# Kernel tuning notes

Hardware: AMD Instinct MI355X
Metric: run time of the kernel (lower is better)

The kernel has to match this reference:

```python
import jax, jax.numpy as jnp
from jax import lax

D_MODEL = 2048
BATCH = 4
SEQ = 2048
DEPTH = 1
DEC_BATCH = 128
DEC_SEQ = 1

BR_W = D_MODEL // 2
N_BRANCH = 3
GMLP_GROUPS = 4
CHUNK = 128
LRU_BLOCKS = 8
LRU_BLOCK = BR_W // LRU_BLOCKS
CONV_W = 4
LRU_C = 8.0
N_MEM = 256
XA_HEADS = 4
XA_HEAD_DIM = BR_W // XA_HEADS
D_FF = 5632
IN_COLS = 5 * BR_W + N_BRANCH * D_MODEL
LN_EPS = 1e-5
ALPHA = (2.0 * DEPTH) ** 0.25
BETA = (8.0 * DEPTH) ** -0.25


def layer_norm(x, g, b):
    xf = x.astype(jnp.float32)
    mu = jnp.mean(xf, axis=-1, keepdims=True)
    var = jnp.mean(jnp.square(xf - mu), axis=-1, keepdims=True)
    return ((xf - mu) * lax.rsqrt(var + LN_EPS) * g.astype(jnp.float32) + b.astype(jnp.float32)).astype(x.dtype)


def swiglu_ffn(x, w_gu, w_down):
    g, u = jnp.split(x @ w_gu, 2, axis=-1)
    return (jax.nn.silu(g) * u) @ w_down


def chunk_spatial_gate(u, v, w_s, b_s):
    bsz, t, c = v.shape
    cl = min(t, CHUNK)
    pad = (-t) % cl
    vp = jnp.pad(v, ((0, 0), (0, pad), (0, 0)))
    nc = (t + pad) // cl
    vc = vp.reshape(bsz, nc, cl, GMLP_GROUPS, c // GMLP_GROUPS)
    mask = jnp.tril(jnp.ones((cl, cl), dtype=bool))
    w = jnp.where(mask, w_s[:, :cl, :cl], jnp.zeros((), w_s.dtype))
    s = jnp.einsum('gts,bnsgc->bntgc', w, vc) + b_s[:, :cl].T[None, None, :, :, None]
    s = s.reshape(bsz, nc * cl, c)[:, :t]
    return u * s


def causal_conv(x, buf, w, b):
    t = x.shape[1]
    xp = jnp.concatenate([buf.astype(x.dtype), x], axis=1)
    out = b
    for k in range(CONV_W):
        out = out + xp[:, k:k + t] * w[k]
    return out, xp[:, -(CONV_W - 1):]


def rg_lru(x, h0, w_a, b_a, w_x, b_x, lam):
    bsz, t, c = x.shape
    xb = x.reshape(bsz, t, LRU_BLOCKS, LRU_BLOCK)
    r = jax.nn.sigmoid((jnp.einsum('btki,kij->btkj', xb, w_a).reshape(bsz, t, c) + b_a).astype(jnp.float32))
    i = jax.nn.sigmoid((jnp.einsum('btki,kij->btkj', xb, w_x).reshape(bsz, t, c) + b_x).astype(jnp.float32))
    log_a = -LRU_C * r * jax.nn.softplus(-lam.astype(jnp.float32))
    a = jnp.exp(log_a)
    bterm = jnp.sqrt(-jnp.expm1(2.0 * log_a)) * (i * x.astype(jnp.float32))
    bterm = bterm.at[:, 0].add(a[:, 0] * h0.astype(jnp.float32))

    def combine(p, q):
        a1, b1 = p
        a2, b2 = q
        return a1 * a2, a2 * b1 + b2

    _, h = lax.associative_scan(combine, (a, bterm), axis=1)
    return h.astype(x.dtype), h[:, -1].astype(x.dtype)


def cross_attention(q, k, v):
    s = jnp.einsum('bthd,bmhd->bhtm', q, k).astype(jnp.float32) * (XA_HEAD_DIM ** -0.5)
    p = jax.nn.softmax(s, axis=-1).astype(v.dtype)
    return jnp.einsum('bhtm,bmhd->bthd', p, v)


def memory_kv(mem, g, b, w_kv):
    bsz = mem.shape[0]
    k, v = jnp.split(layer_norm(mem, g, b) @ w_kv, 2, axis=-1)
    return (k.reshape(bsz, N_MEM, XA_HEADS, XA_HEAD_DIM), v.reshape(bsz, N_MEM, XA_HEADS, XA_HEAD_DIM))


def token_mixer(x, mem_k, mem_v, conv_buf, h0, p):
    bsz, t, _ = x.shape
    z = x @ p['w_in']
    u, v, rx, rg, q, gl = jnp.split(z, [BR_W, 2 * BR_W, 3 * BR_W, 4 * BR_W, 5 * BR_W], axis=-1)
    u = jax.nn.gelu(u)
    v = layer_norm(jax.nn.gelu(v), p['gmlp_ln_g'], p['gmlp_ln_b'])
    y_gmlp = chunk_spatial_gate(u, v, p['gmlp_w_s'], p['gmlp_b_s'])
    xc, new_buf = causal_conv(rx, conv_buf, p['conv_w'], p['conv_b'])
    h, h_last = rg_lru(xc, h0, p['lru_w_a'], p['lru_b_a'], p['lru_w_x'], p['lru_b_x'], p['lru_lambda'])
    y_lru = jax.nn.gelu(rg) * h
    y_xa = cross_attention(q.reshape(bsz, t, XA_HEADS, XA_HEAD_DIM), mem_k, mem_v).reshape(bsz, t, BR_W)
    ys = jnp.stack([y_gmlp, y_lru, y_xa], axis=2)
    proj = jnp.einsum('btkc,kcd->btkd', ys, p['w_branch'])
    gates = jax.nn.sigmoid(gl.reshape(bsz, t, N_BRANCH, D_MODEL) + p['gate_b'])
    merged = jnp.einsum('btkd,btkd->btd', gates, proj)
    return merged @ p['w_out'], v, new_buf, h_last


def decoder_layer(x, mem_k, mem_v, conv_buf, h0, p):
    x = layer_norm(ALPHA * x + 0.5 * swiglu_ffn(x, p['ffn1_w_gu'], p['ffn1_w_down']), p['ln1_g'], p['ln1_b'])
    m, v_rows, new_buf, h_last = token_mixer(x, mem_k, mem_v, conv_buf, h0, p)
    x = layer_norm(ALPHA * x + m, p['ln2_g'], p['ln2_b'])
    x = layer_norm(ALPHA * x + 0.5 * swiglu_ffn(x, p['ffn2_w_gu'], p['ffn2_w_down']), p['ln3_g'], p['ln3_b'])
    return x, v_rows, new_buf, h_last


def _nrm(key, shape, scale):
    return scale * jax.random.normal(key, shape, jnp.float32)


def _gain(key, shape):
    return 1.0 + _nrm(key, shape, 0.02)


def setup_inputs(seed: int = 0) -> dict:
    key = jax.random.key(seed)
    ks = list(jax.random.split(key, 48))
    L, D = DEPTH, D_MODEL
    x_prompt = _nrm(ks[0], (BATCH, SEQ, D), 1.0)
    x_sample = _nrm(ks[1], (DEC_BATCH, DEC_SEQ, D), 1.0)
    mem_prompt = _nrm(ks[2], (BATCH, N_MEM, D), 1.0)
    cache_mem_k = _nrm(ks[3], (L, DEC_BATCH, N_MEM, XA_HEADS, XA_HEAD_DIM), 1.0)
    cache_mem_v = _nrm(ks[4], (L, DEC_BATCH, N_MEM, XA_HEADS, XA_HEAD_DIM), BETA)
    state_conv = _nrm(ks[5], (L, DEC_BATCH, CONV_W - 1, BR_W), 1.0)
    state_lru_h = _nrm(ks[6], (L, DEC_BATCH, BR_W), 0.5)
    ffn1_w_gu = _nrm(ks[7], (L, D, 2 * D_FF), BETA * D ** -0.5)
    ffn1_w_down = _nrm(ks[8], (L, D_FF, D), BETA * D_FF ** -0.5)
    ln1_g = _gain(ks[9], (L, D))
    ln1_b = _nrm(ks[10], (L, D), 0.02)
    w_in = _nrm(ks[11], (L, D, IN_COLS), D ** -0.5)
    gate_b = _nrm(ks[12], (L, N_BRANCH, D), 0.1)
    gmlp_ln_g = _gain(ks[13], (L, BR_W))
    gmlp_ln_b = _nrm(ks[14], (L, BR_W), 0.02)
    gmlp_w_s = _nrm(ks[15], (L, GMLP_GROUPS, CHUNK, CHUNK), CHUNK ** -0.5)
    gmlp_b_s = 1.0 + _nrm(ks[16], (L, GMLP_GROUPS, CHUNK), 0.1)
    conv_w = _nrm(ks[17], (L, CONV_W, BR_W), CONV_W ** -0.5)
    conv_b = _nrm(ks[18], (L, BR_W), 0.02)
    lru_w_a = _nrm(ks[19], (L, LRU_BLOCKS, LRU_BLOCK, LRU_BLOCK), LRU_BLOCK ** -0.5)
    lru_b_a = _nrm(ks[20], (L, BR_W), 0.02)
    lru_w_x = _nrm(ks[21], (L, LRU_BLOCKS, LRU_BLOCK, LRU_BLOCK), LRU_BLOCK ** -0.5)
    lru_b_x = _nrm(ks[22], (L, BR_W), 0.02)
    a_c = jax.random.uniform(ks[23], (L, BR_W), jnp.float32, 0.9, 0.999)
    a_base = a_c ** (1.0 / LRU_C)
    lru_lambda = jnp.log(a_base) - jnp.log1p(-a_base)
    mem_ln_g = _gain(ks[24], (L, D))
    mem_ln_b = _nrm(ks[25], (L, D), 0.02)
    w_mem_kv = jnp.concatenate([_nrm(ks[26], (L, D, BR_W), D ** -0.5),
                                _nrm(ks[27], (L, D, BR_W), BETA * D ** -0.5)], axis=-1)
    w_branch = _nrm(ks[28], (L, N_BRANCH, BR_W, D), BETA * BR_W ** -0.5)
    w_out = _nrm(ks[29], (L, D, D), BETA * D ** -0.5)
    ln2_g = _gain(ks[30], (L, D))
    ln2_b = _nrm(ks[31], (L, D), 0.02)
    ffn2_w_gu = _nrm(ks[32], (L, D, 2 * D_FF), BETA * D ** -0.5)
    ffn2_w_down = _nrm(ks[33], (L, D_FF, D), BETA * D_FF ** -0.5)
    ln3_g = _gain(ks[34], (L, D))
    ln3_b = _nrm(ks[35], (L, D), 0.02)
    return {'x_prompt': x_prompt, 'x_sample': x_sample, 'mem_prompt': mem_prompt,
            'cache_mem_k': cache_mem_k, 'cache_mem_v': cache_mem_v,
            'state_conv': state_conv, 'state_lru_h': state_lru_h,
            'ffn1_w_gu': ffn1_w_gu, 'ffn1_w_down': ffn1_w_down, 'ln1_g': ln1_g, 'ln1_b': ln1_b,
            'w_in': w_in, 'gate_b': gate_b, 'gmlp_ln_g': gmlp_ln_g, 'gmlp_ln_b': gmlp_ln_b,
            'gmlp_w_s': gmlp_w_s, 'gmlp_b_s': gmlp_b_s, 'conv_w': conv_w, 'conv_b': conv_b,
            'lru_w_a': lru_w_a, 'lru_b_a': lru_b_a, 'lru_w_x': lru_w_x, 'lru_b_x': lru_b_x,
            'lru_lambda': lru_lambda, 'mem_ln_g': mem_ln_g, 'mem_ln_b': mem_ln_b, 'w_mem_kv': w_mem_kv,
            'w_branch': w_branch, 'w_out': w_out, 'ln2_g': ln2_g, 'ln2_b': ln2_b,
            'ffn2_w_gu': ffn2_w_gu, 'ffn2_w_down': ffn2_w_down, 'ln3_g': ln3_g, 'ln3_b': ln3_b}


def reference(x_prompt, x_sample, mem_prompt, cache_mem_k, cache_mem_v, state_conv, state_lru_h,
              ffn1_w_gu, ffn1_w_down, ln1_g, ln1_b, w_in, gate_b, gmlp_ln_g, gmlp_ln_b, gmlp_w_s, gmlp_b_s,
              conv_w, conv_b, lru_w_a, lru_b_a, lru_w_x, lru_b_x, lru_lambda, mem_ln_g, mem_ln_b, w_mem_kv,
              w_branch, w_out, ln2_g, ln2_b, ffn2_w_gu, ffn2_w_down, ln3_g, ln3_b):
    xp, xs = x_prompt, x_sample
    bsz_p = x_prompt.shape[0]
    mk_p, mv_p, cb_p, hh_p, cb_s, hh_s, vr_s = [], [], [], [], [], [], []
    for l in range(DEPTH):
        p = {'ffn1_w_gu': ffn1_w_gu[l], 'ffn1_w_down': ffn1_w_down[l], 'ln1_g': ln1_g[l], 'ln1_b': ln1_b[l],
             'w_in': w_in[l], 'gate_b': gate_b[l], 'gmlp_ln_g': gmlp_ln_g[l], 'gmlp_ln_b': gmlp_ln_b[l],
             'gmlp_w_s': gmlp_w_s[l], 'gmlp_b_s': gmlp_b_s[l], 'conv_w': conv_w[l], 'conv_b': conv_b[l],
             'lru_w_a': lru_w_a[l], 'lru_b_a': lru_b_a[l], 'lru_w_x': lru_w_x[l], 'lru_b_x': lru_b_x[l],
             'lru_lambda': lru_lambda[l], 'w_branch': w_branch[l], 'w_out': w_out[l],
             'ln2_g': ln2_g[l], 'ln2_b': ln2_b[l], 'ffn2_w_gu': ffn2_w_gu[l], 'ffn2_w_down': ffn2_w_down[l],
             'ln3_g': ln3_g[l], 'ln3_b': ln3_b[l]}
        k_p, v_p = memory_kv(mem_prompt, mem_ln_g[l], mem_ln_b[l], w_mem_kv[l])
        zbuf = jnp.zeros((bsz_p, CONV_W - 1, BR_W), xp.dtype)
        zh = jnp.zeros((bsz_p, BR_W), xp.dtype)
        xp, _, nb_p, nh_p = decoder_layer(xp, k_p, v_p, zbuf, zh, p)
        xs, vrows_s, nb_s, nh_s = decoder_layer(xs, cache_mem_k[l], cache_mem_v[l], state_conv[l], state_lru_h[l], p)
        mk_p.append(k_p)
        mv_p.append(v_p)
        cb_p.append(nb_p)
        hh_p.append(nh_p)
        cb_s.append(nb_s)
        hh_s.append(nh_s)
        vr_s.append(vrows_s)
    return (xp, xs, jnp.stack(mk_p), jnp.stack(mv_p), jnp.stack(cb_p), jnp.stack(hh_p),
            jnp.stack(cb_s), jnp.stack(hh_s), jnp.stack(vr_s))
```

## Files before the change

### kernel.hip

```cpp
#include <hip/hip_runtime.h>
#include <hip/hip_cooperative_groups.h>
#include <cstdio>
#include <cstdint>
namespace cg = cooperative_groups;

#define LAS __attribute__((address_space(3)))
typedef unsigned short bf16_t;
typedef short bf16x8 __attribute__((ext_vector_type(8)));
typedef short bf16x4 __attribute__((ext_vector_type(4)));
typedef float f32x4 __attribute__((ext_vector_type(4)));
typedef float f32x2 __attribute__((ext_vector_type(2)));
typedef unsigned u32x4 __attribute__((ext_vector_type(4)));
typedef unsigned u32x2 __attribute__((ext_vector_type(2)));

constexpr int D = 2048, FF = 5632, BW = 1024, NZ = 11264;
constexpr int MP = 8192, MS = 128, MR = MP + MS, MPAD = 8448;
constexpr int SEQ = 2048, NB = 4, NMEM = 256, NH = 4, HD = 256;
constexpr float LN_EPS = 1e-5f;
constexpr float ALPHA = 1.189207115002721f;
constexpr int NTHREADS = 512, NWAVES = 8;

constexpr int XCD_BAR_WORDS_ = 3456;
constexpr size_t al256(size_t x) { return (x + 255) & ~(size_t)255; }
constexpr size_t WS_WGU1 = 0;
// ... 106 lines not shown
    for (int i = 0; i < 2; ++i) { int R, C; stage_rc(tid * 16 + i * 8192, R, C); const int Rb = Epi::PERM ? ((R & ~31) + perm32(R & 31)) : R;
        voffA[i] = (unsigned)(R * lda + C) * 2u; voffB[i] = (unsigned)(Rb * ldb + C) * 2u; }
    const size_t kstep = (size_t)(BK * 2);
    const size_t hstepA = (size_t)HALF * lda * 2, hstepB = (size_t)HALF * ldb * 2;
    const unsigned ldsw = (unsigned)wid * 1024u;
    const int aoff = lds_byte(wr * 64 + fr, fq * 8), boff = lds_byte(wc * 32 + fr, fq * 8);
#define PG8_SA(b, h) (((b) * 2 + (h)) * HTB)
#define PG8_SB(b, h) ((4 + (b) * 2 + (h)) * HTB)
#define PG8_STAGE(bufoff, gbase, voff) do { _Pragma("unroll") for (int _i = 0; _i < 2; ++_i) \
        __builtin_amdgcn_global_load_lds((const unsigned*)((const char*)(gbase) + (voff)[_i]), (LAS unsigned*)(lds + (bufoff) + ldsw + _i * 8192), 16, 0, 0); } while (0)
#define PG8_LDA(dst, b, h) do { _Pragma("unroll") for (int m = 0; m < 4; ++m) _Pragma("unroll") for (int k = 0; k < 2; ++k) dst[m][k] = *(const LAS bf16x8*)(lds + PG8_SA(b, h) + aoff + m * 2048 + k * 1024); } while (0)
#define PG8_LDB(dst, b, h) do { _Pragma("unroll") for (int n = 0; n < 2; ++n) _Pragma("unroll") for (int k = 0; k < 2; ++k) dst[n][k] = *(const LAS bf16x8*)(lds + PG8_SB(b, h) + boff + n * 2048 + k * 1024); } while (0)
#define PG8_MMA(ai, bj, At, Bt) do { __builtin_amdgcn_s_setprio(1); _Pragma("unroll") for (int m = 0; m < 4; ++m) _Pragma("unroll") for (int n = 0; n < 2; ++n) _Pragma("unroll") for (int k = 0; k < 2; ++k) \
        acc[ai][bj][m][n] = __builtin_amdgcn_mfma_f32_16x16x32_bf16(Bt[n][k], At[m][k], acc[ai][bj][m][n], 0, 0, 0); __builtin_amdgcn_s_setprio(0); } while (0)
#define PG8_WAIT_V(n) asm volatile("s_waitcnt vmcnt(" #n ")" ::: "memory")
#define PG8_WAIT_L(n) asm volatile("s_waitcnt lgkmcnt(" #n ")" ::: "memory")
#define PG8_BAR __builtin_amdgcn_s_barrier()
#define PG8_SCHED __builtin_amdgcn_sched_barrier(0)
    Unit cur, nxt; int ui = 0;
    if (!S.next(0, cur)) return;
    f32x4 acc[2][2][4][2];
#pragma unroll
    for (int a = 0; a < 2; ++a)
#pragma unroll
        for (int b = 0; b < 2; ++b)
#pragma unroll
            for (int m = 0; m < 4; ++m)
#pragma unroll
                for (int n = 0; n < 2; ++n) acc[a][b][m][n] = (f32x4){0.f, 0.f, 0.f, 0.f};
    bf16x8 At[4][2], B0[2][2], B1[2][2];
    const char* cA = cur.A; const char* cB = cur.B;
    if constexpr (SP2) {
        PG8_STAGE(PG8_SB(0, 0), cB, voffB); PG8_STAGE(PG8_SB(0, 1), cB + hstepB, voffB); PG8_STAGE(PG8_SA(0, 0), cA, voffA); PG8_STAGE(PG8_SA(0, 1), cA + hstepA, voffA);
        if (wr == 1) PG8_BAR;
        PG8_WAIT_V(2); PG8_BAR;
        PG8_STAGE(PG8_SB(1, 0), cB + kstep, voffB); PG8_STAGE(PG8_SA(1, 0), cA + kstep, voffA); PG8_STAGE(PG8_SB(1, 1), cB + hstepB + kstep, voffB);
        PG8_WAIT_V(6); PG8_BAR;
    } else {
        PG8_STAGE(PG8_SB(0, 0), cB, voffB); PG8_STAGE(PG8_SA(0, 0), cA, voffA); PG8_STAGE(PG8_SB(0, 1), cB + hstepB, voffB); PG8_STAGE(PG8_SA(0, 1), cA + hstepA, voffA);
        if (wr == 1) PG8_BAR;
        PG8_WAIT_V(4); PG8_BAR;
        PG8_STAGE(PG8_SB(1, 0), cB + kstep, voffB); PG8_STAGE(PG8_SA(1, 0), cA + kstep, voffA); PG8_STAGE(PG8_SB(1, 1), cB + hstepB + kstep, voffB);
        PG8_WAIT_V(6); PG8_BAR;
    }
    for (;;) {
        const bool has_next = S.next(ui + 1, nxt);
        const char* nA = has_next ? nxt.A : cA; const char* nB = has_next ? nxt.B : cB;
        for (int t = 0; t < nt; t += 2) {
            const bool last = (t == nt - 2);
            const char* a1 = cA + (size_t)(t + 1) * kstep;
            const char* a2 = last ? nA : cA + (size_t)(t + 2) * kstep; const char* b2 = last ? nB : cB + (size_t)(t + 2) * kstep;
            const char* a3 = a2 + kstep; const char* b3 = b2 + kstep;
            if constexpr (SP2) {
            PG8_LDB(B0, 0, 0); PG8_LDB(B1, 0, 1); PG8_SCHED; PG8_LDA(At, 0, 0); PG8_STAGE(PG8_SA(1, 1), a1 + hstepA, voffA);
            PG8_WAIT_V(8); PG8_WAIT_L(0); PG8_BAR; PG8_MMA(0, 0, At, B0); PG8_MMA(0, 1, At, B1); PG8_BAR; PG8_SCHED;
            PG8_LDA(At, 0, 1); PG8_STAGE(PG8_SB(0, 0), b2, voffB); PG8_STAGE(PG8_SB(0, 1), b2 + hstepB, voffB); PG8_STAGE(PG8_SA(0, 0), a2, voffA);
            PG8_WAIT_V(8); PG8_WAIT_L(0); PG8_BAR; PG8_MMA(1, 0, At, B0); PG8_MMA(1, 1, At, B1); PG8_BAR; PG8_SCHED;
            PG8_LDB(B0, 1, 0); PG8_LDB(B1, 1, 1); PG8_SCHED; PG8_LDA(At, 1, 0); PG8_STAGE(PG8_SA(0, 1), a2 + hstepA, voffA);
            PG8_WAIT_V(8); PG8_WAIT_L(0); PG8_BAR; PG8_MMA(0, 0, At, B0); PG8_MMA(0, 1, At, B1); PG8_BAR; PG8_SCHED;
            PG8_LDA(At, 1, 1); PG8_STAGE(PG8_SB(1, 0), b3, voffB); PG8_STAGE(PG8_SB(1, 1), b3 + hstepB, voffB); PG8_STAGE(PG8_SA(1, 0), a3, voffA);
            PG8_WAIT_V(8); PG8_WAIT_L(0); PG8_BAR; PG8_MMA(1, 0, At, B0); PG8_MMA(1, 1, At, B1); PG8_BAR; PG8_SCHED;
            } else {
            PG8_LDB(B0, 0, 0); PG8_SCHED; PG8_LDA(At, 0, 0); PG8_STAGE(PG8_SA(1, 1), a1 + hstepA, voffA);
            PG8_WAIT_L(8); PG8_BAR; PG8_WAIT_L(0); PG8_MMA(0, 0, At, B0); PG8_BAR; PG8_SCHED;
            PG8_LDB(B1, 0, 1); PG8_STAGE(PG8_SB(0, 0), b2, voffB);
            PG8_BAR; PG8_WAIT_L(0); PG8_MMA(0, 1, At, B1); PG8_BAR;
            PG8_LDA(At, 0, 1); PG8_STAGE(PG8_SA(0, 0), a2, voffA);
            PG8_BAR; PG8_WAIT_L(0); PG8_MMA(1, 0, At, B0); PG8_BAR; PG8_SCHED;
            PG8_STAGE(PG8_SB(0, 1), b2 + hstepB, voffB);
            PG8_WAIT_V(6); PG8_BAR; PG8_MMA(1, 1, At, B1); PG8_BAR;
            PG8_LDB(B0, 1, 0); PG8_SCHED; PG8_LDA(At, 1, 0); PG8_STAGE(PG8_SA(0, 1), a2 + hstepA, voffA);
            PG8_WAIT_L(8); PG8_BAR; PG8_WAIT_L(0); PG8_MMA(0, 0, At, B0); PG8_BAR; PG8_SCHED;
            PG8_LDB(B1, 1, 1); PG8_STAGE(PG8_SB(1, 0), b3, voffB);
            PG8_BAR; PG8_WAIT_L(0); PG8_MMA(0, 1, At, B1); PG8_BAR;
            PG8_LDA(At, 1, 1); PG8_STAGE(PG8_SA(1, 0), a3, voffA);
            PG8_BAR; PG8_WAIT_L(0); PG8_MMA(1, 0, At, B0); PG8_BAR; PG8_SCHED;
            PG8_STAGE(PG8_SB(1, 1), b3 + hstepB, voffB);
            PG8_WAIT_V(6); PG8_BAR; PG8_MMA(1, 1, At, B1); PG8_BAR;
            }
        }
        if constexpr (ALIGN_EPI) { if (wr == 0) PG8_BAR; }
        E(acc, cur, wr, wc, fr, fq);
        if (!has_next) break;
#pragma unroll
        for (int a = 0; a < 2; ++a)
#pragma unroll
            for (int b = 0; b < 2; ++b)
#pragma unroll
                for (int m = 0; m < 4; ++m)
#pragma unroll
                    for (int n = 0; n < 2; ++n) acc[a][b][m][n] = (f32x4){0.f, 0.f, 0.f, 0.f};
        cur = nxt; cA = nA; cB = nB; ++ui;
        if constexpr (ALIGN_EPI) { if (wr == 1) PG8_BAR; }
    }
    PG8_WAIT_V(0);
    if constexpr (!ALIGN_EPI) { if (wr == 0) PG8_BAR; }
    PG8_BAR;
#undef PG8_SA
#undef PG8_SB
#undef PG8_STAGE
#undef PG8_LDA
#undef PG8_LDB
#undef PG8_MMA
#undef PG8_WAIT_V
#undef PG8_WAIT_L
#undef PG8_BAR
#undef PG8_SCHED
}


struct EpiSwiglu {
    static constexpr bool PERM = true;
    bf16_t* H; int ldh;
    __device__ __forceinline__ void operator()(const f32x4 (&acc)[2][2][4][2], const Unit& u, int wr, int wc, int fr, int fq) const {
        const int row0 = u.pm * BM + wr * 64 + fr, col0 = u.pn * HALF + wc * 32 + 8 * fq;
#pragma unroll
        for (int ai = 0; ai < 2; ++ai)
#pragma unroll
            for (int m = 0; m < 4; ++m) {
                bf16_t* rowp = H + (size_t)(row0 + ai * HALF + m * 16) * ldh + col0;
                f32x4 v0, v1;
#pragma unroll
                for (int j = 0; j < 4; ++j) { v0[j] = siluf_(acc[ai][0][m][0][j]) * acc[ai][1][m][0][j]; v1[j] = siluf_(acc[ai][0][m][1][j]) * acc[ai][1][m][1][j]; }
                u32x4 w; w.x = cvt_pk_bf16(v0[0], v0[1]); w.y = cvt_pk_bf16(v0[2], v0[3]); w.z = cvt_pk_bf16(v1[0], v1[1]); w.w = cvt_pk_bf16(v1[2], v1[3]);
                *(u32x4*)rowp = w;
            }
    }
};
struct EpiResid {
    static constexpr bool PERM = false;
    float* Y; const float* res; float alpha, scale; bool stream;
    __device__ __forceinline__ void operator()(const f32x4 (&acc)[2][2][4][2], const Unit& u, int wr, int wc, int fr, int fq) const {
        const int row0 = u.pm * BM + wr * 64 + fr, col0 = u.pn * BM + wc * 32 + 4 * fq;
#pragma unroll
        for (int ai = 0; ai < 2; ++ai)
#pragma unroll
            for (int m2 = 0; m2 < 2; ++m2) {
                f32x4 xv[2][2][2];
#pragma unroll
                for (int mm = 0; mm < 2; ++mm)
#pragma unroll
                    for (int bj = 0; bj < 2; ++bj)
#pragma unroll
                        for (int n = 0; n < 2; ++n) { const f32x4* rp = (const f32x4*)(res + (size_t)(row0 + ai * HALF + (2 * m2 + mm) * 16) * D + col0 + bj * HALF + n * 16); xv[mm][bj][n] = stream ? __builtin_nontemporal_load(rp) : *rp; }
#pragma unroll
                for (int mm = 0; mm < 2; ++mm)
#pragma unroll
                    for (int bj = 0; bj < 2; ++bj)
#pragma unroll
                        for (int n = 0; n < 2; ++n) *(f32x4*)(Y + (size_t)(row0 + ai * HALF + (2 * m2 + mm) * 16) * D + col0 + bj * HALF + n * 16) = xv[mm][bj][n] * alpha + acc[ai][bj][2 * m2 + mm][n] * scale;
            }
    }
};
struct EpiWin {
    static constexpr bool PERM = true;
    bf16_t* Z; const LAS float* gate_b; float* outK; float* outV; bf16_t* KB; bf16_t* VT;
    __device__ __forceinline__ void operator()(const f32x4 (&acc)[2][2][4][2], const Unit& u, int wr, int wc, int fr, int fq) const {
        const int row0 = u.pm * BM + wr * 64 + fr, col0 = u.pn * BM + wc * 32 + 8 * fq;
        if (u.kind == 0) {
            const int mode = (u.pn < 8) ? 1 : (u.pn < 12) ? 0 : (u.pn < 16) ? 1 : (u.pn < 20) ? 0 : 2;
            f32x4 gb[2][2];
#pragma unroll
            for (int bj = 0; bj < 2; ++bj)
#pragma unroll
                for (int n = 0; n < 2; ++n) gb[bj][n] = (mode == 2) ? *(const LAS f32x4*)(gate_b + (col0 - 5120) + bj * HALF + 4 * n) : (f32x4){0.f, 0.f, 0.f, 0.f};
#pragma unroll
            for (int ai = 0; ai < 2; ++ai)
#pragma unroll
                for (int m = 0; m < 4; ++m) {
                    bf16_t* rowp = Z + (size_t)(row0 + ai * HALF + m * 16) * NZ + col0;
#pragma unroll
                    for (int bj = 0; bj < 2; ++bj) {
                        f32x4 v0 = acc[ai][bj][m][0], v1 = acc[ai][bj][m][1];
                        if (mode == 1) {
#pragma unroll
                            for (int j = 0; j < 4; ++j) { v0[j] = gelu_tanh(v0[j]); v1[j] = gelu_tanh(v1[j]); }
                        } else if (mode == 2) {
#pragma unroll
                            for (int j = 0; j < 4; ++j) { v0[j] = sigmoidf_(v0[j] + gb[bj][0][j]); v1[j] = sigmoidf_(v1[j] + gb[bj][1][j]); }
                        }
                        u32x4 w; w.x = cvt_pk_bf16(v0[0], v0[1]); w.y = cvt_pk_bf16(v0[2], v0[3]); w.z = cvt_pk_bf16(v1[0], v1[1]); w.w = cvt_pk_bf16(v1[2], v1[3]);
                        *(u32x4*)(rowp + bj * HALF) = w;
                    }
                }
        } else if (u.kind == 1) {
            const bool isk = u.pn < 4; const int c0 = col0 - (isk ? 0 : 1024);
            float* ob = isk ? outK : outV;
#pragma unroll
            for (int ai = 0; ai < 2; ++ai)
#pragma unroll
                for (int m = 0; m < 4; ++m) {
                    const size_t off = (size_t)(row0 + ai * HALF + m * 16) * 1024 + c0;
#pragma unroll
                    for (int bj = 0; bj < 2; ++bj) {
                        const f32x4 v0 = acc[ai][bj][m][0], v1 = acc[ai][bj][m][1];
                        __builtin_nontemporal_store(v0, (f32x4*)(ob + off + bj * HALF)); __builtin_nontemporal_store(v1, (f32x4*)(ob + off + bj * HALF + 4));
                        if (isk) { u32x4 w; w.x = cvt_pk_bf16(v0[0], v0[1]); w.y = cvt_pk_bf16(v0[2], v0[3]); w.z = cvt_pk_bf16(v1[0], v1[1]); w.w = cvt_pk_bf16(v1[2], v1[3]); *(u32x4*)(KB + off + bj * HALF) = w; }
                    }
                }
        } else {
#pragma unroll
            for (int ai = 0; ai < 2; ++ai)
#pragma unroll
                for (int m = 0; m < 4; ++m) {
                    bf16_t* rowp = VT + (size_t)(row0 + ai * HALF + m * 16) * 1024 + col0;
#pragma unroll
                    for (int bj = 0; bj < 2; ++bj) {
                        const f32x4 v0 = acc[ai][bj][m][0], v1 = acc[ai][bj][m][1];
                        u32x4 w; w.x = cvt_pk_bf16(v0[0], v0[1]); w.y = cvt_pk_bf16(v0[2], v0[3]); w.z = cvt_pk_bf16(v1[0], v1[1]); w.w = cvt_pk_bf16(v1[2], v1[3]);
                        *(u32x4*)(rowp + bj * HALF) = w;
                    }
                }
        }
    }
};
struct EpiMerge {
    static constexpr bool PERM = false;
    const bf16_t* Z; float* MG; bf16_t* MB;
    template <int KI> __device__ __forceinline__ void body(const f32x4 (&acc)[2][2][4][2], const Unit& u, int wr, int wc, int fr, int fq) const {
        const int row0 = u.pm * BM + wr * 64 + fr, col0 = u.pn * BM + wc * 32 + 4 * fq;
#pragma unroll
        for (int ai = 0; ai < 2; ++ai)
#pragma unroll
            for (int m2 = 0; m2 < 2; ++m2) {
                u32x2 gw[2][2][2]; f32x4 mg[2][2][2];
#pragma unroll
                for (int mm = 0; mm < 2; ++mm)
#pragma unroll
                    for (int bj = 0; bj < 2; ++bj)
#pragma unroll
                        for (int n = 0; n < 2; ++n) {
                            const int r = row0 + ai * HALF + (2 * m2 + mm) * 16;
                            gw[mm][bj][n] = *(const u32x2*)(Z + (size_t)r * NZ + 5120 + KI * 2048 + col0 + bj * HALF + n * 16);
                            if (KI > 0) mg[mm][bj][n] = *(const f32x4*)(MG + (size_t)r * D + col0 + bj * HALF + n * 16);
                        }
#pragma unroll
                for (int mm = 0; mm < 2; ++mm)
#pragma unroll
                    for (int bj = 0; bj < 2; ++bj)
#pragma unroll
                        for (int n = 0; n < 2; ++n) {
                            const int r = row0 + ai * HALF + (2 * m2 + mm) * 16;
                            const size_t off = (size_t)r * D + col0 + bj * HALF + n * 16;
                            const u32x2 g2 = gw[mm][bj][n];
                            f32x4 v = (f32x4){bflo(g2.x), bfhi(g2.x), bflo(g2.y), bfhi(g2.y)} * acc[ai][bj][2 * m2 + mm][n];
                            if (KI > 0) v += mg[mm][bj][n];
                            if (KI < 2) *(f32x4*)(MG + off) = v;
                            else { u32x2 w; w.x = cvt_pk_bf16(v[0], v[1]); w.y = cvt_pk_bf16(v[2], v[3]); *(u32x2*)(MB + off) = w; }
                        }
            }
    }
    __device__ __forceinline__ void operator()(const f32x4 (&acc)[2][2][4][2], const Unit& u, int wr, int wc, int fr, int fq) const {
        if (u.kind == 0) body<0>(acc, u, wr, wc, fr, fq); else if (u.kind == 1) body<1>(acc, u, wr, wc, fr, fq); else body<2>(acc, u, wr, wc, fr, fq);
    }
};
}

#ifndef PHMASK
#define PHMASK 0xFFFFFFFFu
#endif
#ifndef GREP
#define GREP 1
#endif
#ifndef NREP
#define NREP 1
#endif
#define PHON(n) (((PHMASK) >> (n)) & 1u)
#define LDS_WAIT() asm volatile("s_waitcnt lgkmcnt(0)" ::: "memory")

__device__ __forceinline__ void transpose_item(const float* W, int N, bf16_t* WT, int ldk, int k0, int n0, int dst_row0, LAS float* scr, int lane) {
    f32x4 v[8];
    const int n4 = (lane & 7) * 4, kr = lane >> 3;
#pragma unroll
    for (int i = 0; i < 8; ++i) v[i] = __builtin_nontemporal_load((const f32x4*)(W + (size_t)(k0 + kr + 8 * i) * N + n0 + n4));
#pragma unroll
    for (int i = 0; i < 8; ++i) { LAS float* d = scr + (kr + 8 * i) * 33 + n4; d[0] = v[i][0]; d[1] = v[i][1]; d[2] = v[i][2]; d[3] = v[i][3]; }
    LDS_WAIT(); asm volatile("" ::: "memory");
    const int c = lane & 7;
#pragma unroll
    for (int j = 0; j < 4; ++j) { const int n = (lane >> 3) + 8 * j; const LAS float* s = scr + (8 * c) * 33 + n;
        u32x4 o; o.x = cvt_pk_bf16(s[0 * 33], s[1 * 33]); o.y = cvt_pk_bf16(s[2 * 33], s[3 * 33]); o.z = cvt_pk_bf16(s[4 * 33], s[5 * 33]); o.w = cvt_pk_bf16(s[6 * 33], s[7 * 33]);
        *(u32x4*)(WT + (size_t)(dst_row0 + n) * ldk + k0 + 8 * c) = o; }
    LDS_WAIT(); asm volatile("" ::: "memory");
}
__device__ __forceinline__ void ln_row(const float* yrow, const float* g, const float* b, float* of, bf16_t* ob, int lane) {
    f32x4 v[8]; float s = 0.f;
#pragma unroll
    for (int j = 0; j < 8; ++j) { v[j] = *(const f32x4*)(yrow + 4 * lane + 256 * j); s += (v[j][0] + v[j][1]) + (v[j][2] + v[j][3]); }
    const float mean = wave_sum(s) * (1.f / D); float s2 = 0.f;
#pragma unroll
    for (int j = 0; j < 8; ++j) { v[j] = v[j] - mean; s2 += (v[j][0] * v[j][0] + v[j][1] * v[j][1]) + (v[j][2] * v[j][2] + v[j][3] * v[j][3]); }
    const float rstd = 1.0f / sqrtf(wave_sum(s2) * (1.f / D) + LN_EPS);
#pragma unroll
    for (int j = 0; j < 8; ++j) {
        const f32x4 gg = *(const f32x4*)(g + 4 * lane + 256 * j), bb = *(const f32x4*)(b + 4 * lane + 256 * j);
        const f32x4 o = v[j] * rstd * gg + bb;
        if (of) __builtin_nontemporal_store(o, (f32x4*)(of + 4 * lane + 256 * j));
        if (ob) { u32x2 w; w.x = cvt_pk_bf16(o[0], o[1]); w.y = cvt_pk_bf16(o[2], o[3]); *(u32x2*)(ob + 4 * lane + 256 * j) = w; }
    }
}

#define XB_TMO      128
#define XB_XCNT(j)  (256  + 64 * (j))
#define XB_XSUB(j)  (1280 + 64 * (j))
#define XB_XGEN(j)  (2304 + 64 * (j))
#define XB_TOP      3328
#define XB_TOPGEN   3392
#define XCD_BAR_WORDS 3456
#define XB_SPIN_CAP (1u << 22)
__device__ __forceinline__ unsigned xb_ld(unsigned* p)              { return __hip_atomic_load(p, __ATOMIC_RELAXED, __HIP_MEMORY_SCOPE_AGENT); }
__device__ __forceinline__ unsigned xb_add(unsigned* p, unsigned v) { return __hip_atomic_fetch_add(p, v, __ATOMIC_RELAXED, __HIP_MEMORY_SCOPE_AGENT); }
__device__ __forceinline__ unsigned xb_xcc_id() { return (unsigned)__builtin_amdgcn_s_getreg((3 << 11) | 20) & 0xFu; }
#define XB_SPIN(cond, bar) do { unsigned _sp = 0; while (cond) { __builtin_amdgcn_s_sleep(1); \
    if ((++_sp & 255u) == 0u) { if (xb_ld(&(bar)[XB_TMO])) break; if (_sp > XB_SPIN_CAP) { atomicAdd(&(bar)[XB_TMO], 1u); break; } } } } while (0)
struct XcdBarrier { unsigned* bar; unsigned x; volatile LAS unsigned* st; };
__device__ __forceinline__ XcdBarrier xcd_barrier_post(unsigned* bar, volatile LAS unsigned* st) {
    XcdBarrier b; b.bar = bar; b.x = xb_xcc_id(); b.st = st;
    if (threadIdx.x == 0) (void)xb_add(&bar[XB_XCNT(b.x)], 1u);
    return b;
}
__device__ __forceinline__ void xcd_barrier_complete(unsigned* bar, unsigned x, unsigned& nloc, unsigned& nx) {
    const unsigned G = gridDim.x * gridDim.y * gridDim.z;
    unsigned sum, cnt, mine, sp = 0u;
    for (;;) {
        sum = 0u; cnt = 0u; mine = 0u;
#pragma unroll
        for (unsigned j = 0; j < 16; ++j) { const unsigned c = xb_ld(&bar[XB_XCNT(j)]); sum += c; cnt += (c > 0u) ? 1u : 0u; mine = (j == x) ? c : mine; }
        if (sum == G) break;
        __builtin_amdgcn_s_sleep(1);
        if ((++sp & 255u) == 0u) { if (xb_ld(&bar[XB_TMO])) break; if (sp > XB_SPIN_CAP) { atomicAdd(&bar[XB_TMO], 1u); break; } }
    }
    nloc = mine > 0u ? mine : 1u; nx = cnt > 0u ? cnt : 1u;
}
__device__ __forceinline__ void xcd_barrier(const XcdBarrier& b) {
    asm volatile("s_waitcnt vmcnt(0)" ::: "memory");
    __syncthreads();
// ... 461 lines not shown
            f32x2 pa[15], hh[15];
#pragma unroll
            for (int j = 0; j < 15; ++j) { pa[j] = (f32x2){1.f, 1.f}; hh[j] = (f32x2){0.f, 0.f};
                if (j < n) { pa[j] = *(const f32x2*)(SUM + (size_t)((cb + j) * 2 + 0) * BW + ch); hh[j] = *(const f32x2*)(SUM + (size_t)((cb + j) * 2 + 1) * BW + ch); } }
#pragma unroll
            for (int j = 0; j < 15; ++j) carry = pa[j] * carry + hh[j];
        }
#pragma unroll 8
        for (int i = 0; i < 32; ++i) {
            const int r = c * 128 + rq * 32 + i;
            const f32x2 hl = __builtin_nontemporal_load((const f32x2*)(HL + (size_t)r * BW + ch)), ac = __builtin_nontemporal_load((const f32x2*)(AC + (size_t)r * BW + ch));
            const f32x2 hv = hl + ac * carry;
            const unsigned rw = *(const unsigned*)(Z + (size_t)r * NZ + 3072 + ch);
            *(unsigned*)(YS + (size_t)r * 3072 + 1024 + ch) = cvt_pk_bf16(bflo(rw) * hv[0], bfhi(rw) * hv[1]);
            if (n == 15 && rq == 3 && i == 31) *(f32x2*)(out + O_HP + (size_t)(c >> 4) * BW + ch) = hv;
        }
    }
    if (PHON(10)) {
        LAS bf16_t* VL = (LAS bf16_t*)lds;
        for (int e = bid * NTHREADS + tid; e < MS * BW / 2; e += G * NTHREADS) {
            const int r = e / (BW / 2), c2 = (e % (BW / 2)) * 2, g = c2 >> 8;
            const float w00 = P.in[I_WS][(size_t)g * 128 * 128], b0 = P.in[I_BS][g * 128];
            const unsigned vw = *(const unsigned*)(VP + (size_t)(MP + r) * BW + c2), uw = *(const unsigned*)(Z + (size_t)(MP + r) * NZ + c2);
            *(unsigned*)(YS + (size_t)(MP + r) * 3072 + c2) = cvt_pk_bf16(bflo(uw) * (w00 * bflo(vw) + b0), bfhi(uw) * (w00 * bfhi(vw) + b0));
        }
        for (int it = bid; it < 256; it += G) {
            const int g = it & 3, cn = it >> 2;
            const int r0 = cn * 128;
            __syncthreads();
            {
                u32x4 vt8[8];
#pragma unroll
                for (int i = 0; i < 8; ++i) { const int e = tid + i * NTHREADS, s = e >> 5, c8 = (e & 31) * 8; vt8[i] = *(const u32x4*)(VP + (size_t)(r0 + s) * BW + g * 256 + c8); }
#pragma unroll
                for (int i = 0; i < 8; ++i) { const int e = tid + i * NTHREADS, s = e >> 5, c8 = (e & 31) * 8; *(LAS u32x4*)(VL + s * 264 + c8) = vt8[i]; }
            }
            __syncthreads();
            const int fr = lane & 15, fq = lane >> 4;
            bf16x8 vf[2][4];
#pragma unroll
            for (int ct = 0; ct < 2; ++ct)
#pragma unroll
                for (int ks = 0; ks < 4; ++ks) {
                    bf16x8 t;
#pragma unroll
                    for (int j = 0; j < 8; ++j) t[j] = (short)VL[(ks * 32 + fq * 8 + j) * 264 + (2 * wave + ct) * 16 + fr];
                    vf[ct][ks] = t;
                }
            const bf16_t* wsp = WSP + (size_t)g * 128 * 128;
            u32x2 uwp[8][2];
#pragma unroll
            for (int tt = 0; tt < 8; ++tt)
#pragma unroll
                for (int ct = 0; ct < 2; ++ct) uwp[tt][ct] = *(const u32x2*)(Z + (size_t)(r0 + tt * 16 + fr) * NZ + g * 256 + (2 * wave + ct) * 16 + 4 * fq);
#pragma unroll
            for (int tt = 0; tt < 8; ++tt) {
                f32x4 o0 = (f32x4){0.f, 0.f, 0.f, 0.f}, o1 = o0;
#pragma unroll
                for (int ks = 0; ks < 4; ++ks) {
                    const bf16x8 wf = *(const bf16x8*)(wsp + (size_t)(tt * 16 + fr) * 128 + ks * 32 + fq * 8);
                    o0 = __builtin_amdgcn_mfma_f32_16x16x32_bf16(vf[0][ks], wf, o0, 0, 0, 0);
                    o1 = __builtin_amdgcn_mfma_f32_16x16x32_bf16(vf[1][ks], wf, o1, 0, 0, 0);
                }
                if ((tt & 3) == 3) asm volatile("" ::: "memory");
                const int t = tt * 16 + fr; const float bs = P.in[I_BS][g * 128 + t];
                const size_t r = (size_t)(r0 + t);
#pragma unroll
                for (int ct = 0; ct < 2; ++ct) {
                    const f32x4 o = ct ? o1 : o0;
                    const int cc = g * 256 + (2 * wave + ct) * 16 + 4 * fq;
                    const u32x2 uw = uwp[tt][ct];
                    u32x2 w; w.x = cvt_pk_bf16(bflo(uw.x) * (o[0] + bs), bfhi(uw.x) * (o[1] + bs)); w.y = cvt_pk_bf16(bflo(uw.y) * (o[2] + bs), bfhi(uw.y) * (o[3] + bs));
                    *(u32x2*)(YS + r * 3072 + cc) = w;
                }
            }
        }
        __syncthreads();
    }
    GRID_BAR();

    if (PHON(11)) {
        skinny<1>(lds, bid, G, wave, lane, YS + (size_t)MP * 3 * BW, 3 * BW, WBR, BW, BW, nullptr, nullptr, 0.f, 0.f, Z + (size_t)MP * NZ, XB + (size_t)MP * D);
        pg8::BranchSched S{YS, WBR, G, bid};
        pg8::EpiMerge E{Z, Y, XB};
        pg8::gemm_phase<pg8::BranchSched, pg8::EpiMerge, true, true>(lds, BW, 3 * BW, BW, S, E);
    }
    GRID_BAR();
    if (PHON(12)) {
        skinny<0>(lds, bid, G, wave, lane, XB + (size_t)MP * D, D, WOUT, D, D, Y + (size_t)MP * D, X1 + (size_t)MP * D, ALPHA, 1.0f, nullptr, nullptr);
        pg8::PlainSched S{XB, WOUT, 32, 8, D, D, G, bid};
        pg8::EpiResid E{Y, X1, ALPHA, 1.0f, false};
        pg8::gemm_phase<pg8::PlainSched, pg8::EpiResid, true, true>(lds, D, D, D, S, E);
    }
    GRID_BAR();
    if (PHON(13)) for (int r = gw; r < MR; r += NGW) ln_row(Y + (size_t)r * D, P.in[I_LN2G], P.in[I_LN2B], X1 + (size_t)r * D, XB + (size_t)r * D, lane);
    GRID_BAR();
    if (PHON(14)) {
        pg8::PlainSched S{XB, WGU2, 33, 44, D, D, G, bid};
        pg8::EpiSwiglu E{H, FF};
        pg8::gemm_phase<pg8::PlainSched, pg8::EpiSwiglu, true, true>(lds, D, D, D, S, E);
    }
    GRID_BAR();
    if (PHON(15)) {
        skinny<0>(lds, bid, G, wave, lane, H + (size_t)MP * FF, FF, WD2, FF, FF, Y + (size_t)MP * D, X1 + (size_t)MP * D, ALPHA, 0.5f, nullptr, nullptr);
        pg8::PlainSched S{H, WD2, 32, 8, FF, FF, G, bid};
        pg8::EpiResid E{Y, X1, ALPHA, 0.5f, false};
        pg8::gemm_phase<pg8::PlainSched, pg8::EpiResid, true, true>(lds, FF, FF, FF, S, E);
    }
    GRID_BAR();
    if (PHON(16)) for (int r = gw; r < MR; r += NGW) ln_row(Y + (size_t)r * D, P.in[I_LN3G], P.in[I_LN3B], out + O_Y + (size_t)r * D, nullptr, lane);
}

extern "C" void kernel_launch(void* const* d_in, const int* in_sizes, int n_in, void* d_out, int out_size, void* d_ws, size_t ws_size, hipStream_t stream) {
    static int grid = 0;
    if (grid == 0) {
        if (n_in != 35 || (size_t)out_size != O_END || ws_size < WS_END) { fprintf(stderr, "kernel_launch: unexpected shapes: n_in %d out %d (want %zu) ws %zu (need %zu)\n", n_in, out_size, (size_t)O_END, ws_size, (size_t)WS_END); grid = -1; return; }
        int dev = 0, cus = 0, per_cu = 0;
        hipGetDevice(&dev);
        hipDeviceGetAttribute(&cus, hipDeviceAttributeMultiprocessorCount, dev);
        hipFuncSetAttribute((const void*)fwd_kernel, hipFuncAttributeMaxDynamicSharedMemorySize, LDS_BYTES);
        hipOccupancyMaxActiveBlocksPerMultiprocessor(&per_cu, (const void*)fwd_kernel, NTHREADS, LDS_BYTES);
        if (per_cu < 1) { fprintf(stderr, "kernel_launch: occupancy query says %d blocks/CU\n", per_cu); per_cu = 1; }
        (void)hipGetLastError();
        grid = cus;
    }
    if (grid < 0) return;
    Params p{};
    for (int i = 0; i < 35; ++i) p.in[i] = (const float*)d_in[i];
    p.out = (float*)d_out; p.ws = (unsigned char*)d_ws;
    (void)hipMemsetAsync((char*)d_ws + WS_BAR, 0, (size_t)XCD_BAR_WORDS_ * 4, stream);
    void* args[] = {&p};
    hipError_t e = hipLaunchCooperativeKernel((const void*)fwd_kernel, dim3(grid), dim3(NTHREADS), args, LDS_BYTES, stream);
    if (e != hipSuccess) fprintf(stderr, "cooperative launch failed: %s (grid %d)\n", hipGetErrorString(e), grid);
}
```

Baseline: 1.965 ms.

## Chain branch-merge GEMMs in registers by rescaling accumulators with gate ratios

The branch projection GEMM units for the three mixer branches no longer write and reload an fp32 partial-merge buffer between branches. The accumulator tile stays in registers across consecutive units: after each non-final branch it is multiplied by the ratio of the current gate to the next gate (gates clamped at 1e-6, reciprocal via rcp). After the final branch it is multiplied by the last gate and stored as bf16. This removes two fp32 round trips over an 8192x2048 buffer. It depends on the scheduler giving the same block the three kinds of a tile in order. Dividing by gates can add rounding error when a gate is near zero.

```diff
diff --git a/kernel.hip b/kernel.hip
--- a/kernel.hip
+++ b/kernel.hip
@@ -212,6 +212,9 @@
         if constexpr (ALIGN_EPI) { if (wr == 0) PG8_BAR; }
         E(acc, cur, wr, wc, fr, fq);
         if (!has_next) break;
+        bool keep = false;
+        if constexpr (Epi::CAN_KEEP) keep = (cur.kind < 2);
+        if (!keep) {
 #pragma unroll
         for (int a = 0; a < 2; ++a)
 #pragma unroll
@@ -220,6 +223,7 @@
                 for (int m = 0; m < 4; ++m)
 #pragma unroll
                     for (int n = 0; n < 2; ++n) acc[a][b][m][n] = (f32x4){0.f, 0.f, 0.f, 0.f};
+        }
         cur = nxt; cA = nA; cB = nB; ++ui;
         if constexpr (ALIGN_EPI) { if (wr == 1) PG8_BAR; }
     }
@@ -240,7 +244,7 @@
 
 
 struct EpiSwiglu {
-    static constexpr bool PERM = true;
+    static constexpr bool PERM = true, CAN_KEEP = false;
     bf16_t* H; int ldh;
     __device__ __forceinline__ void operator()(const f32x4 (&acc)[2][2][4][2], const Unit& u, int wr, int wc, int fr, int fq) const {
         const int row0 = u.pm * BM + wr * 64 + fr, col0 = u.pn * HALF + wc * 32 + 8 * fq;
@@ -258,7 +262,7 @@
     }
 };
 struct EpiResid {
-    static constexpr bool PERM = false;
+    static constexpr bool PERM = false, CAN_KEEP = false;
     float* Y; const float* res; float alpha, scale; bool stream;
     __device__ __forceinline__ void operator()(const f32x4 (&acc)[2][2][4][2], const Unit& u, int wr, int wc, int fr, int fq) const {
         const int row0 = u.pm * BM + wr * 64 + fr, col0 = u.pn * BM + wc * 32 + 4 * fq;
@@ -283,7 +287,7 @@
     }
 };
 struct EpiWin {
-    static constexpr bool PERM = true;
+    static constexpr bool PERM = true, CAN_KEEP = false;
     bf16_t* Z; const LAS float* gate_b; float* outK; float* outV; bf16_t* KB; bf16_t* VT;
     __device__ __forceinline__ void operator()(const f32x4 (&acc)[2][2][4][2], const Unit& u, int wr, int wc, int fr, int fq) const {
         const int row0 = u.pm * BM + wr * 64 + fr, col0 = u.pn * BM + wc * 32 + 8 * fq;
@@ -345,43 +349,46 @@
     }
 };
 struct EpiMerge {
-    static constexpr bool PERM = false;
-    const bf16_t* Z; float* MG; bf16_t* MB;
-    template <int KI> __device__ __forceinline__ void body(const f32x4 (&acc)[2][2][4][2], const Unit& u, int wr, int wc, int fr, int fq) const {
-        const int row0 = u.pm * BM + wr * 64 + fr, col0 = u.pn * BM + wc * 32 + 4 * fq;
+    static constexpr bool PERM = true, CAN_KEEP = true;
+    const bf16_t* Z; bf16_t* MB;
+    __device__ __forceinline__ void operator()(f32x4 (&acc)[2][2][4][2], const Unit& u, int wr, int wc, int fr, int fq) const {
+        const int row0 = u.pm * BM + wr * 64 + fr, col0 = u.pn * BM + wc * 32 + 8 * fq;
+        const bool last = (u.kind == 2);
+        const int koff = 5120 + u.kind * 2048, noff = last ? 0 : 2048;
 #pragma unroll
         for (int ai = 0; ai < 2; ++ai)
 #pragma unroll
             for (int m2 = 0; m2 < 2; ++m2) {
-                u32x2 gw[2][2][2]; f32x4 mg[2][2][2];
+                u32x4 ga[2][2], gb[2][2];
 #pragma unroll
                 for (int mm = 0; mm < 2; ++mm)
 #pragma unroll
-                    for (int bj = 0; bj < 2; ++bj)
-#pragma unroll
-                        for (int n = 0; n < 2; ++n) {
-                            const int r = row0 + ai * HALF + (2 * m2 + mm) * 16;
-                            gw[mm][bj][n] = *(const u32x2*)(Z + (size_t)r * NZ + 5120 + KI * 2048 + col0 + bj * HALF + n * 16);
-                            if (KI > 0) mg[mm][bj][n] = *(const f32x4*)(MG + (size_t)r * D + col0 + bj * HALF + n * 16);
+                    for (int bj = 0; bj < 2; ++bj) {
+                        const bf16_t* zp = Z + (size_t)(row0 + ai * HALF + (2 * m2 + mm) * 16) * NZ + koff + col0 + bj * HALF;
+                        ga[mm][bj] = *(const u32x4*)zp;
+                        gb[mm][bj] = *(const u32x4*)(zp + noff);
+                    }
+#pragma unroll
+                for (int mm = 0; mm < 2; ++mm)
+#pragma unroll
+                    for (int bj = 0; bj < 2; ++bj) {
+                        const int m = 2 * m2 + mm;
+                        const u32x4 a4 = ga[mm][bj], b4 = gb[mm][bj];
+                        f32x4 g0 = (f32x4){bflo(a4.x), bfhi(a4.x), bflo(a4.y), bfhi(a4.y)}, g1 = (f32x4){bflo(a4.z), bfhi(a4.z), bflo(a4.w), bfhi(a4.w)};
+                        const f32x4 h0 = (f32x4){bflo(b4.x), bfhi(b4.x), bflo(b4.y), bfhi(b4.y)}, h1 = (f32x4){bflo(b4.z), bfhi(b4.z), bflo(b4.w), bfhi(b4.w)};
+#pragma unroll
+                        for (int j = 0; j < 4; ++j) {
+                            g0[j] = fmaxf(g0[j], 1e-6f) * (last ? 1.0f : __builtin_amdgcn_rcpf(fmaxf(h0[j], 1e-6f)));
+                            g1[j] = fmaxf(g1[j], 1e-6f) * (last ? 1.0f : __builtin_amdgcn_rcpf(fmaxf(h1[j], 1e-6f)));
                         }
-#pragma unroll
-                for (int mm = 0; mm < 2; ++mm)
-#pragma unroll
-                    for (int bj = 0; bj < 2; ++bj)
-#pragma unroll
-                        for (int n = 0; n < 2; ++n) {
-                            const int r = row0 + ai * HALF + (2 * m2 + mm) * 16;
-                            const size_t off = (size_t)r * D + col0 + bj * HALF + n * 16;
-                            const u32x2 g2 = gw[mm][bj][n];
-                            f32x4 v = (f32x4){bflo(g2.x), bfhi(g2.x), bflo(g2.y), bfhi(g2.y)} * acc[ai][bj][2 * m2 + mm][n];
-                            if (KI > 0) v += mg[mm][bj][n];
-                            if (KI < 2) *(f32x4*)(MG + off) = v;
-                            else { u32x2 w; w.x = cvt_pk_bf16(v[0], v[1]); w.y = cvt_pk_bf16(v[2], v[3]); *(u32x2*)(MB + off) = w; }
+                        acc[ai][bj][m][0] *= g0; acc[ai][bj][m][1] *= g1;
+                        if (last) {
+                            const f32x4 v0 = acc[ai][bj][m][0], v1 = acc[ai][bj][m][1];
+                            u32x4 w; w.x = cvt_pk_bf16(v0[0], v0[1]); w.y = cvt_pk_bf16(v0[2], v0[3]); w.z = cvt_pk_bf16(v1[0], v1[1]); w.w = cvt_pk_bf16(v1[2], v1[3]);
+                            *(u32x4*)(MB + (size_t)(row0 + ai * HALF + m * 16) * D + col0 + bj * HALF) = w;
                         }
-            }
-    }
-    __device__ __forceinline__ void operator()(const f32x4 (&acc)[2][2][4][2], const Unit& u, int wr, int wc, int fr, int fq) const {
-        if (u.kind == 0) body<0>(acc, u, wr, wc, fr, fq); else if (u.kind == 1) body<1>(acc, u, wr, wc, fr, fq); else body<2>(acc, u, wr, wc, fr, fq);
+                    }
+            }
     }
 };
 }
@@ -1009,7 +1016,7 @@
     if (PHON(11)) {
         skinny<1>(lds, bid, G, wave, lane, YS + (size_t)MP * 3 * BW, 3 * BW, WBR, BW, BW, nullptr, nullptr, 0.f, 0.f, Z + (size_t)MP * NZ, XB + (size_t)MP * D);
         pg8::BranchSched S{YS, WBR, G, bid};
-        pg8::EpiMerge E{Z, Y, XB};
+        pg8::EpiMerge E{Z, XB};
         pg8::gemm_phase<pg8::BranchSched, pg8::EpiMerge, true, true>(lds, BW, 3 * BW, BW, S, E);
     }
     GRID_BAR();
```

New measurement: 1.948 ms. About the same (-0.9%).
